# Optimization experiments

Hardware: AMD Instinct MI355X
Metric: run time of the kernel (lower is better)

Reference implementation:

```python
"""Hybrid bidirectional encoder block: parallel RG-LRU and windowed GQA mixers with sigmoid-gated merge.

Inputs:
  x: (BATCH, SEQ, D_MODEL) float32 residual stream.
  Per-layer parameters are stacked on a leading DEPTH axis.
Output: (BATCH, SEQ, D_MODEL).

Per layer:
  xn = RMSNorm(x)
  [u, g_lru, q, k, v, z_gate] = xn @ W_in               (single combined input projection)
  Mixer A: u -> centred depthwise conv (width 4) -> forward RG-LRU + backward RG-LRU (separate
           gate/decay params), summed, times gelu(g_lru)
  Mixer B: windowed GQA (|t-s| <= 128) with bidirectional ALiBi and a learned per-head sink logit,
           computed over banded 128-query blocks
  merge:   y = sigmoid(z_A) * y_A + sigmoid(z_B) * y_B ; x = x + y @ W_out
  x = x + SwiGLU(RMSNorm(x))
Final RMSNorm.
"""
import jax, jax.numpy as jnp
from jax import lax

D_MODEL = 1024
BATCH = 2
SEQ = 8192
DEPTH = 1

LRU_WIDTH = D_MODEL
LRU_HEADS = 16
LRU_BLOCK = LRU_WIDTH // LRU_HEADS
CONV_WIDTH = 4
CONV_LEFT = 2
RGLRU_C = 8.0
N_DIR = 2
N_HEADS = 16
N_KV_HEADS = 4
HEAD_DIM = 64
GROUP = N_HEADS // N_KV_HEADS
WINDOW = 128
BLOCK = 128
D_FF = ((8 * D_MODEL // 3 + 255) // 256) * 256
N_BRANCH = 2
Q_W = N_HEADS * HEAD_DIM
KV_W = N_KV_HEADS * HEAD_DIM
IN_W = 2 * LRU_WIDTH + Q_W + 2 * KV_W + N_BRANCH * D_MODEL
EPS = 1e-6
NEG_INF = -1e30


def rmsnorm(x, g):
    xf = x.astype(jnp.float32)
    y = xf * lax.rsqrt(jnp.mean(xf * xf, axis=-1, keepdims=True) + EPS)
    return (y * g.astype(jnp.float32)).astype(x.dtype)


def centred_depthwise_conv(u, w, b):
    s = u.shape[1]
    up = jnp.pad(u, ((0, 0), (CONV_LEFT, CONV_WIDTH - 1 - CONV_LEFT), (0, 0)))
    out = up[:, 0:s] * w[0]
    for k in range(1, CONV_WIDTH):
        out = out + up[:, k:k + s] * w[k]
    return out + b


def _linear_combine(left, right):
    a1, b1 = left
    a2, b2 = right
    return a1 * a2, a2 * b1 + b2


def rg_lru(u, lam, wa, ba, wx, bx, reverse):
    bsz, s, c = u.shape
    ub = u.reshape(bsz, s, LRU_HEADS, LRU_BLOCK)
    r = jax.nn.sigmoid(jnp.einsum("bshi,hij->bshj", ub, wa.astype(jnp.float32)).reshape(bsz, s, c) + ba.astype(jnp.float32))
    i = jax.nn.sigmoid(jnp.einsum("bshi,hij->bshj", ub, wx.astype(jnp.float32)).reshape(bsz, s, c) + bx.astype(jnp.float32))
    log_a = -RGLRU_C * r * jax.nn.softplus(-lam.astype(jnp.float32))
    a = jnp.exp(log_a)
    beta = jnp.sqrt(jnp.maximum(-jnp.expm1(2.0 * log_a), 0.0))
    _, h = lax.associative_scan(_linear_combine, (a, beta * (i * u)), axis=1, reverse=reverse)
    return h


def banded_alibi_sink_attention(q, k, v, sink):
    bsz, s = q.shape[0], q.shape[1]
    nb = s // BLOCK
    qb = (q.astype(jnp.float32) * (HEAD_DIM ** -0.5)).reshape(bsz, nb, BLOCK, N_KV_HEADS, GROUP, HEAD_DIM)

    def key_blocks(t):
        tp = jnp.pad(t.astype(jnp.float32), ((0, 0), (BLOCK, BLOCK), (0, 0), (0, 0)))
        tp = tp.reshape(bsz, nb + 2, BLOCK, N_KV_HEADS, HEAD_DIM)
        return jnp.concatenate([tp[:, j:j + nb] for j in range(3)], axis=2)

    kb = key_blocks(k)
    vb = key_blocks(v)
    scores = jnp.einsum("bnqkgd,bnskd->bnkgqs", qb, kb)

    q_loc = jnp.arange(BLOCK)
    k_loc = jnp.arange(3 * BLOCK)
    dist = q_loc[:, None] + BLOCK - k_loc[None, :]
    kpos = jnp.arange(nb)[:, None] * BLOCK - BLOCK + k_loc[None, :]
    valid = (jnp.abs(dist) <= WINDOW)[None] & ((kpos >= 0) & (kpos < s))[:, None, :]

    slopes = jnp.exp2(-8.0 * (jnp.arange(N_HEADS, dtype=jnp.float32) + 1.0) / N_HEADS)
    alibi = -slopes.reshape(N_KV_HEADS, GROUP, 1, 1) * jnp.abs(dist).astype(jnp.float32)
    scores = jnp.where(valid[None, :, None, None], scores + alibi, NEG_INF)

    sink_l = sink.astype(jnp.float32).reshape(1, 1, N_KV_HEADS, GROUP, 1, 1)
    m = jnp.maximum(jnp.max(scores, axis=-1, keepdims=True), sink_l)
    p = jnp.exp(scores - m)
    denom = jnp.sum(p, axis=-1, keepdims=True) + jnp.exp(sink_l - m)
    o = jnp.einsum("bnkgqs,bnskd->bnqkgd", p / denom, vb)
    return o.reshape(bsz, s, Q_W)


def setup_inputs(seed: int = 0) -> dict:
    key = jax.random.key(seed)
    ks = jax.random.split(key, 20)
    f32 = jnp.float32
    x = jax.random.normal(ks[0], (BATCH, SEQ, D_MODEL), f32)
    norm_mix_g = 1.0 + 0.05 * jax.random.normal(ks[1], (DEPTH, D_MODEL), f32)
    w_in = jax.random.normal(ks[2], (DEPTH, D_MODEL, IN_W), f32) * D_MODEL ** -0.5
    b_gate = 0.01 * jax.random.normal(ks[3], (DEPTH, N_BRANCH * D_MODEL), f32)
    conv_w = jax.random.normal(ks[4], (DEPTH, CONV_WIDTH, LRU_WIDTH), f32) * CONV_WIDTH ** -0.5
    conv_b = 0.01 * jax.random.normal(ks[5], (DEPTH, LRU_WIDTH), f32)
    u = jax.random.uniform(ks[6], (DEPTH, N_DIR, LRU_WIDTH), f32, minval=0.9, maxval=0.999)
    p = u ** (1.0 / RGLRU_C)
    lru_lambda = jnp.log(p) - jnp.log1p(-p)
    lru_wa = jax.random.normal(ks[7], (DEPTH, N_DIR, LRU_HEADS, LRU_BLOCK, LRU_BLOCK), f32) * LRU_BLOCK ** -0.5
    lru_ba = 0.01 * jax.random.normal(ks[8], (DEPTH, N_DIR, LRU_WIDTH), f32)
    lru_wx = jax.random.normal(ks[9], (DEPTH, N_DIR, LRU_HEADS, LRU_BLOCK, LRU_BLOCK), f32) * LRU_BLOCK ** -0.5
    lru_bx = 0.01 * jax.random.normal(ks[10], (DEPTH, N_DIR, LRU_WIDTH), f32)
    attn_sink = 0.5 * jax.random.normal(ks[11], (DEPTH, N_HEADS), f32)
    w_out = jax.random.normal(ks[12], (DEPTH, D_MODEL, D_MODEL), f32) * D_MODEL ** -0.5
    norm_ffn_g = 1.0 + 0.05 * jax.random.normal(ks[13], (DEPTH, D_MODEL), f32)
    w_ffn_in = jax.random.normal(ks[14], (DEPTH, D_MODEL, 2 * D_FF), f32) * D_MODEL ** -0.5
    w_ffn_out = jax.random.normal(ks[15], (DEPTH, D_FF, D_MODEL), f32) * D_FF ** -0.5
    norm_final_g = 1.0 + 0.05 * jax.random.normal(ks[16], (D_MODEL,), f32)
    return {"x": x, "norm_mix_g": norm_mix_g, "w_in": w_in, "b_gate": b_gate,
            "conv_w": conv_w, "conv_b": conv_b, "lru_lambda": lru_lambda,
            "lru_wa": lru_wa, "lru_ba": lru_ba, "lru_wx": lru_wx, "lru_bx": lru_bx,
            "attn_sink": attn_sink, "w_out": w_out, "norm_ffn_g": norm_ffn_g,
            "w_ffn_in": w_ffn_in, "w_ffn_out": w_ffn_out, "norm_final_g": norm_final_g}


def reference(x, norm_mix_g, w_in, b_gate, conv_w, conv_b, lru_lambda, lru_wa, lru_ba,
              lru_wx, lru_bx, attn_sink, w_out, norm_ffn_g, w_ffn_in, w_ffn_out, norm_final_g):
    bsz, s, _ = x.shape
    splits = [LRU_WIDTH, 2 * LRU_WIDTH, 2 * LRU_WIDTH + Q_W, 2 * LRU_WIDTH + Q_W + KV_W,
              2 * LRU_WIDTH + Q_W + 2 * KV_W]
    for l in range(DEPTH):
        xn = rmsnorm(x, norm_mix_g[l])
        proj = xn @ w_in[l]
        u, g_lru, q, k, v, z = jnp.split(proj, splits, axis=-1)

        uc = centred_depthwise_conv(u, conv_w[l], conv_b[l]).astype(jnp.float32)
        h_fwd = rg_lru(uc, lru_lambda[l, 0], lru_wa[l, 0], lru_ba[l, 0], lru_wx[l, 0], lru_bx[l, 0], False)
        h_bwd = rg_lru(uc, lru_lambda[l, 1], lru_wa[l, 1], lru_ba[l, 1], lru_wx[l, 1], lru_bx[l, 1], True)
        y_a = ((h_fwd + h_bwd) * jax.nn.gelu(g_lru.astype(jnp.float32))).astype(x.dtype)

        y_b = banded_alibi_sink_attention(
            q.reshape(bsz, s, N_HEADS, HEAD_DIM),
            k.reshape(bsz, s, N_KV_HEADS, HEAD_DIM),
            v.reshape(bsz, s, N_KV_HEADS, HEAD_DIM),
            attn_sink[l]).astype(x.dtype)

        gates = jax.nn.sigmoid(z + b_gate[l]).reshape(bsz, s, N_BRANCH, D_MODEL)
        merged = gates[:, :, 0] * y_a + gates[:, :, 1] * y_b
        x = x + merged @ w_out[l]

        xn2 = rmsnorm(x, norm_ffn_g[l])
        gu = xn2 @ w_ffn_in[l]
        ff_gate, ff_up = jnp.split(gu, [D_FF], axis=-1)
        x = x + (jax.nn.silu(ff_gate) * ff_up) @ w_ffn_out[l]
    return rmsnorm(x, norm_final_g)
```

## Files before the change

### kernel.hip

```cpp
#include <hip/hip_runtime.h>
#include <hip/hip_cooperative_groups.h>
#include <cstdio>
#include <cstdint>
namespace cg = cooperative_groups;
namespace pg8 {
#define PG8_LAS __attribute__((address_space(3)))
typedef unsigned short bf16_t;
typedef short bf16x8 __attribute__((ext_vector_type(8)));
typedef float f32x4 __attribute__((ext_vector_type(4)));
typedef unsigned u32x4 __attribute__((ext_vector_type(4)));
constexpr int BM = 256, BK = 64, HALF = 128, HTB = HALF * BK * 2  , STAGE_BYTES = 8 * HTB, NXCD = 8, WGM = 8;

__host__ __device__ __forceinline__ int lds_byte(int r, int c) { const int st = (r >> 4) * 2 + (c >> 5), rr = r & 15, cc = c & 31, ob = rr * 64 + cc * 2; return st * 1024 + (ob ^ (((ob >> 9) & 1) << 5)); }
__host__ __device__ __forceinline__ void stage_rc(int b, int& R, int& C) { const int st = b / 1024, sb = b % 1024, swz = sb ^ (((sb >> 9) & 1) << 5); R = (st >> 1) * 16 + swz / 64; C = (st & 1) * 32 + (swz % 64) / 2; }
__host__ __device__ __forceinline__ int perm32(int rho) { const int n = rho >> 4, i = rho & 15; return 8 * (i >> 2) + 4 * n + (i & 3); }

struct Unit { int pm, pn; };
struct Gemm { const bf16_t* A; const bf16_t* Bt; int M, N, K; };

struct StaticOrder {
    int nM, nN, nwg, G, c;
    __host__ __device__ void init(int M, int N, int G_, int c_) { nM = M / BM; nN = N / BM; nwg = nM * nN; G = G_; c = c_; }
    __host__ __device__ bool next(int i, Unit& u) const {
        const long L = (long)i * G + c; if (L >= nwg) return false;
// ... 10 lines not shown
constexpr float RMS_EPS = 1e-6f;
struct EpiProj {
    static constexpr bool PERM = true, AFTER_DRAIN = false;
    bf16_t* proj; bf16_t* vt; const float* ss; float qscale;
    __device__ __forceinline__ void operator()(const f32x4 (&acc)[2][2][4][2], const Unit& u, int wr, int wc, int fr, int fq) const {
        const int row0 = u.pm * BM + wr * 64 + fr, ct = wc * 32 + 8 * fq;
        const float sc = (u.pn >= 8 && u.pn < 12) ? qscale : 1.f;
        if (u.pn != 13) {
            bf16_t* base = proj + (size_t)u.pn * BM + ct;
#pragma unroll
            for (int ai = 0; ai < 2; ++ai)
#pragma unroll
                for (int m = 0; m < 4; ++m) { const int row = row0 + ai * HALF + m * 16; const float rs = rsqrtf(ss[row] * (1.0f / 1024.0f) + RMS_EPS) * sc;
#pragma unroll
                    for (int bj = 0; bj < 2; ++bj) { const f32x4 v0 = acc[ai][bj][m][0] * rs, v1 = acc[ai][bj][m][1] * rs;
                        u32x4 w; w.x = cvt_pk_bf16(v0[0], v0[1]); w.y = cvt_pk_bf16(v0[2], v0[3]); w.z = cvt_pk_bf16(v1[0], v1[1]); w.w = cvt_pk_bf16(v1[2], v1[3]);
                        *(u32x4*)(base + (size_t)row * 5632 + bj * HALF) = w; } }
        } else {
#pragma unroll
            for (int ai = 0; ai < 2; ++ai)
#pragma unroll
                for (int m = 0; m < 4; ++m) { const int row = row0 + ai * HALF + m * 16; const float rs = rsqrtf(ss[row] * (1.0f / 1024.0f) + RMS_EPS);
                    const int b = row >> 13, s = row & 8191;
#pragma unroll
                    for (int bj = 0; bj < 2; ++bj)
#pragma unroll
                        for (int n = 0; n < 2; ++n) { const f32x4 v = acc[ai][bj][m][n] * rs;
#pragma unroll
                            for (int e = 0; e < 4; ++e) { const int cidx = bj * HALF + ct + 4 * n + e, g = cidx >> 6, d = cidx & 63;
                                vt[(size_t)((b * 4 + g) * 64 + d) * 8192 + s] = (bf16_t)(cvt_pk_bf16(v[e], 0.f) & 0xffffu); } } }
        }
    }
};
struct EpiResid {
    static constexpr bool PERM = false, AFTER_DRAIN = false;
    const float* base; float* out; bf16_t* ob; float* ss;
    __device__ __forceinline__ void operator()(const f32x4 (&acc)[2][2][4][2], const Unit& u, int wr, int wc, int fr, int fq) const {
        const int col0 = u.pn * BM + wc * 32 + 4 * fq;
#pragma unroll
        for (int ai = 0; ai < 2; ++ai)
#pragma unroll
            for (int m = 0; m < 4; ++m) { const int row = u.pm * BM + ai * HALF + wr * 64 + m * 16 + fr; const size_t off = (size_t)row * 1024 + col0; float q = 0.f;
#pragma unroll
                for (int bj = 0; bj < 2; ++bj)
#pragma unroll
                    for (int n = 0; n < 2; ++n) { const size_t o_ = off + bj * HALF + n * 16; const f32x4 bs = *(const f32x4*)(base + o_); const f32x4 o = bs + acc[ai][bj][m][n];
                        *(f32x4*)(out + o_) = o; q += (o[0] * o[0] + o[1] * o[1]) + (o[2] * o[2] + o[3] * o[3]);
                        if (ob) { u32x2 w; w.x = cvt_pk_bf16(o[0], o[1]); w.y = cvt_pk_bf16(o[2], o[3]); *(u32x2*)(ob + o_) = w; } }
                q += __shfl_xor(q, 16); q += __shfl_xor(q, 32);
                if (fq == 0) atomicAdd(ss + row, q);
                if (m & 1) asm volatile("" ::: "memory"); }
    }
};
struct EpiSwiGLU {
    static constexpr bool PERM = true, AFTER_DRAIN = false;
    bf16_t* H; const float* ss;
    __device__ __forceinline__ void operator()(const f32x4 (&acc)[2][2][4][2], const Unit& u, int wr, int wc, int fr, int fq) const {
        const int row0 = u.pm * BM + wr * 64 + fr, col = u.pn * HALF + wc * 32 + 8 * fq;
#pragma unroll
        for (int ai = 0; ai < 2; ++ai)
#pragma unroll
            for (int m = 0; m < 4; ++m) { const int row = row0 + ai * HALF + m * 16; const float rs = rsqrtf(ss[row] * (1.0f / 1024.0f) + RMS_EPS);
                float hv[8];
#pragma unroll
                for (int n = 0; n < 2; ++n) { const f32x4 g = acc[ai][0][m][n] * rs, up = acc[ai][1][m][n] * rs;
#pragma unroll
                    for (int e = 0; e < 4; ++e) { const float sg = __builtin_amdgcn_rcpf(1.f + __builtin_amdgcn_exp2f(-1.4426950408889634f * g[e])); hv[4 * n + e] = g[e] * sg * up[e]; } }
                u32x4 w; w.x = cvt_pk_bf16(hv[0], hv[1]); w.y = cvt_pk_bf16(hv[2], hv[3]); w.z = cvt_pk_bf16(hv[4], hv[5]); w.w = cvt_pk_bf16(hv[6], hv[7]);
                *(u32x4*)(H + (size_t)row * 2816 + col) = w; }
    }
};
template <class Epi, class Sched, bool ALIGN_EPI = false, bool SP2 = false>
__device__ __forceinline__ void gemm_phase(PG8_LAS unsigned char* lds, const Gemm g, const Sched& S, const Epi& E) {
    const int tid = threadIdx.x, wid = __builtin_amdgcn_readfirstlane(tid >> 6), lane = tid & 63, wr = wid >> 2, wc = wid & 3, fr = lane & 15, fq = lane >> 4;
    const int K = g.K, nt = K / BK;
    unsigned voffA[2], voffB[2];
#pragma unroll
    for (int i = 0; i < 2; ++i) { int R, C; stage_rc(tid * 16 + i * 8192, R, C); const int Rb = Epi::PERM ? ((R & ~31) + perm32(R & 31)) : R;
        voffA[i] = (unsigned)(R * K + C) * 2u; voffB[i] = (unsigned)(Rb * K + C) * 2u; }
    const size_t kstep = (size_t)(BK * 2);
    const size_t hstep = (size_t)HALF * K * 2;
// ... 182 lines not shown

__device__ __forceinline__ void xcd_barrier(const XcdBarrier& b) {
    asm volatile("s_waitcnt vmcnt(0)" ::: "memory");
    __syncthreads();
    if (threadIdx.x == 0) {
        unsigned* bar = b.bar;
        __builtin_amdgcn_s_waitcnt(0);
        unsigned nloc = b.st[0], nx = b.st[1];
        if (nloc == 0u) { xcd_barrier_complete(bar, b.x, nloc, nx); b.st[0] = nloc; b.st[1] = nx; }
        const unsigned old = xb_add(&bar[XB_XSUB(b.x)], 1u);
        const unsigned gen = old / nloc;
        if (old + 1u == (gen + 1u) * nloc) {
            __builtin_amdgcn_fence(__ATOMIC_RELEASE, "agent");
            asm volatile("s_waitcnt vmcnt(0)" ::: "memory");
            const unsigned og = xb_add(&bar[XB_TOP], 1u);
            const unsigned tg = og / nx;
            if (og + 1u == (tg + 1u) * nx) xb_add(&bar[XB_TOPGEN], 1u);
            else XB_SPIN(xb_ld(&bar[XB_TOPGEN]) == tg, bar);
            __builtin_amdgcn_fence(__ATOMIC_ACQUIRE, "agent");
            xb_add(&bar[XB_XGEN(b.x)], 1u);
            asm volatile("s_waitcnt vmcnt(0)" ::: "memory");
        } else {
            XB_SPIN(xb_ld(&bar[XB_XGEN(b.x)]) == gen, bar);
            __builtin_amdgcn_fence(__ATOMIC_ACQUIRE, "agent");
            asm volatile("s_waitcnt vmcnt(0)" ::: "memory");
        }
    }
    __syncthreads();
}

template <int MODE>
__device__ __forceinline__ void transpose_item(const float* W, int K, int N, const float* gk, bf16* WT, LAS float* scr, int item, int lane) {
    const int nblk = N / 32, kb = item / nblk, nb = item % nblk, k0 = 64 * kb, n0 = 32 * nb;
#pragma unroll 8
    for (int i = 0; i < 32; ++i) { const int kk = 2 * i + (lane >> 5); float w = W[(size_t)(k0 + kk) * N + n0 + (lane & 31)]; if (gk) w *= gk[k0 + kk]; scr[kk * 33 + (lane & 31)] = w; }
    asm volatile("s_waitcnt lgkmcnt(0)" ::: "memory");
    const int c = lane & 7;
#pragma unroll
    for (int j = 0; j < 4; ++j) { const int n = (lane >> 3) + 8 * j; const LAS float* s = scr + (8 * c) * 33 + n;
        u32x4 o; o.x = pkbf(s[0 * 33], s[1 * 33]); o.y = pkbf(s[2 * 33], s[3 * 33]); o.z = pkbf(s[4 * 33], s[5 * 33]); o.w = pkbf(s[6 * 33], s[7 * 33]);
        const int nn = n0 + n; int drow = nn;
        if (MODE == 1) drow = (nn < DFF) ? ((nn >> 7) * 256 + (nn & 127)) : (((nn - DFF) >> 7) * 256 + 128 + ((nn - DFF) & 127));
        *(u32x4*)(WT + (size_t)drow * K + k0 + 8 * c) = o; }
    asm volatile("s_waitcnt lgkmcnt(0)" ::: "memory");
}

constexpr int KS_OFF = 0, KS_PITCH = 144, VTS_OFF = 320 * KS_PITCH, VTS_PITCH = 656;
__device__ __forceinline__ int crow(int r, int hi) { return (r & 3) + 8 * (r >> 2) + 4 * hi; }
__device__ __forceinline__ void attn_unit(LAS unsigned char* lds, bf16* proj, const bf16* vt, const float* sink, int b, int g, int qb, int tid) {
    const int lane = tid & 63, wave = __builtin_amdgcn_readfirstlane(tid >> 6), r32 = lane & 31, hi = lane >> 5;
    const int q0 = 64 * qb, kb = q0 - 128; const size_t rowbase = (size_t)b * S_;
    for (int id = tid; id < 2560; id += NTHR) { const int kr = id >> 3, c = id & 7, s = kb + kr; u32x4 v = {0u, 0u, 0u, 0u};
        if (s >= 0 && s < S_) v = *(const u32x4*)(proj + (rowbase + s) * INW + 3072 + 64 * g + 8 * c);
        *(LAS u32x4*)(lds + KS_OFF + kr * KS_PITCH + c * 16) = v; }
    for (int id = tid; id < 2560; id += NTHR) { const int d = id / 40, c = id - 40 * d, s = kb + 8 * c; u32x4 v = {0u, 0u, 0u, 0u};
        if (s >= 0 && s < S_) v = *(const u32x4*)(vt + (size_t)((b * 4 + g) * 64 + d) * S_ + s);
        *(LAS u32x4*)(lds + VTS_OFF + d * VTS_PITCH + c * 16) = v; }
    const int hh = 4 * g + (wave >> 1), qh = wave & 1, t = q0 + 32 * qh + r32;
    bf16* qp = proj + (rowbase + t) * INW + 2048 + 64 * hh;
    bf16x8 qf[4];
#pragma unroll
    for (int ds = 0; ds < 4; ++ds) qf[ds] = *(const bf16x8*)(qp + 16 * ds + 8 * hi);
    const float slope2 = exp2f(-0.5f * (float)(hh + 1)) * LOG2E, sink2 = sink[hh] * LOG2E;
    __syncthreads();
    float m = sink2, l = (hi == 0) ? 1.f : 0.f;
    f32x16 o0, o1;
#pragma unroll
    for (int i = 0; i < 16; ++i) { o0[i] = 0.f; o1[i] = 0.f; }
    for (int j = 0; j < 9; ++j) {
        const int kt = 32 * qh + 32 * j;
        f32x16 p;
#pragma unroll
        for (int i = 0; i < 16; ++i) p[i] = 0.f;
#pragma unroll
        for (int ds = 0; ds < 4; ++ds) { const bf16x8 kf = *(const LAS bf16x8*)(lds + KS_OFF + (kt + r32) * KS_PITCH + 32 * ds + 16 * hi);
            p = __builtin_amdgcn_mfma_f32_32x32x16_bf16(kf, qf[ds], p, 0, 0, 0); }
        float mx = -1e30f;
#pragma unroll
        for (int i = 0; i < 16; ++i) { const int kk = crow(i, hi), dist = r32 + 128 - 32 * j - kk, sa = kb + kt + kk;
            const bool valid = (dist <= 128) && (dist >= -128) && (sa >= 0) && (sa < S_);
            const float sc = valid ? (p[i] - slope2 * fabsf((float)dist)) : -1e30f; p[i] = sc; mx = fmaxf(mx, sc); }
        mx = fmaxf(mx, __shfl_xor(mx, 32));
        const float mnew = fmaxf(m, mx), alpha = ex2(m - mnew); m = mnew;
        float rs = 0.f;
#pragma unroll
        for (int i = 0; i < 16; ++i) { p[i] = ex2(p[i] - mnew); rs += p[i]; }
        l = l * alpha + rs;
#pragma unroll
        for (int i = 0; i < 16; ++i) { o0[i] *= alpha; o1[i] *= alpha; }
        u32x4 w0, w1;
        w0.x = pkbf(p[0], p[1]); w0.y = pkbf(p[2], p[3]); w0.z = pkbf(p[4], p[5]); w0.w = pkbf(p[6], p[7]);
        w1.x = pkbf(p[8], p[9]); w1.y = pkbf(p[10], p[11]); w1.z = pkbf(p[12], p[13]); w1.w = pkbf(p[14], p[15]);
        const bf16x8 pb0 = __builtin_bit_cast(bf16x8, w0), pb1 = __builtin_bit_cast(bf16x8, w1);
#pragma unroll
        for (int s = 0; s < 2; ++s) {
            const LAS unsigned char* vp = lds + VTS_OFF + r32 * VTS_PITCH + 2 * (kt + 16 * s + 4 * hi);
            u32x2 a0 = *(const LAS u32x2*)(vp), a1 = *(const LAS u32x2*)(vp + 16);
            u32x2 c0 = *(const LAS u32x2*)(vp + 32 * VTS_PITCH), c1 = *(const LAS u32x2*)(vp + 32 * VTS_PITCH + 16);
            u32x4 va = {a0.x, a0.y, a1.x, a1.y}, vc = {c0.x, c0.y, c1.x, c1.y};
            o0 = __builtin_amdgcn_mfma_f32_32x32x16_bf16(__builtin_bit_cast(bf16x8, va), s == 0 ? pb0 : pb1, o0, 0, 0, 0);
            o1 = __builtin_amdgcn_mfma_f32_32x32x16_bf16(__builtin_bit_cast(bf16x8, vc), s == 0 ? pb0 : pb1, o1, 0, 0, 0);
        }
    }
    l += __shfl_xor(l, 32);
    const float inv = 1.f / l;
#pragma unroll
    for (int g4 = 0; g4 < 4; ++g4) {
        u32x2 w; w.x = pkbf(o0[4 * g4] * inv, o0[4 * g4 + 1] * inv); w.y = pkbf(o0[4 * g4 + 2] * inv, o0[4 * g4 + 3] * inv);
        *(u32x2*)(qp + 8 * g4 + 4 * hi) = w;
        u32x2 w2; w2.x = pkbf(o1[4 * g4] * inv, o1[4 * g4 + 1] * inv); w2.y = pkbf(o1[4 * g4 + 2] * inv, o1[4 * g4 + 3] * inv);
        *(u32x2*)(qp + 32 + 8 * g4 + 4 * hi) = w2;
    }
    __syncthreads();
}

constexpr int SU_OFF = 0, SUCB_OFF = 16896, SUCB_PITCH = 144, SUCF_OFF = 35328, SAGG_OFF = 68608, SCAR_OFF = 76800, SBG_OFF = 80896, SCW_OFF = 81408, SWG_OFF = 82688;
template <bool PASS2>
__device__ __forceinline__ void scan_run(LAS unsigned char* lds, const bf16* proj, const bf16* wg, const float* conv_w, const float* conv_b, const float* lam, const float* lba, const float* lbx,
                                         const float* b_gate, f32x4* cagg, bf16* merged, int b, int h, int j0, int tid) {
    const int lane = tid & 63, wave = __builtin_amdgcn_readfirstlane(tid >> 6), cg_ = wave & 3, th = wave >> 2, c16 = lane & 15, q = lane >> 4;
    const size_t rowbase = (size_t)b * S_;
    u32x4 pu[3];
#define SC_LOAD_U(jj) do { _Pragma("unroll") for (int k_ = 0; k_ < 3; ++k_) { const int id_ = tid + NTHR * k_; pu[k_] = (u32x4){0u, 0u, 0u, 0u}; \
        if (id_ < 131 * 8) { const int rr_ = id_ >> 3, c_ = id_ & 7, t_ = (jj) * 128 - 2 + rr_; if (t_ >= 0 && t_ < S_) pu[k_] = *(const u32x4*)(proj + (rowbase + t_) * INW + 64 * h + 8 * c_); } } } while (0)
#define SC_STORE_U() do { _Pragma("unroll") for (int k_ = 0; k_ < 3; ++k_) { const int id_ = tid + NTHR * k_; if (id_ < 131 * 8) *(LAS u32x4*)(lds + SU_OFF + (id_ >> 3) * 128 + (id_ & 7) * 16) = pu[k_]; } } while (0)
    SC_LOAD_U(j0);
#pragma unroll
    for (int k = 0; k < 4; ++k) { const int id = tid + NTHR * k; *(LAS u32x4*)(lds + SWG_OFF + id * 16) = *(const u32x4*)(wg + (size_t)h * 16384 + id * 8); }
    const int ch = 16 * cg_ + c16, gch = 64 * h + ch;
    float ba_[2], bx_[2], sp8[2];
#pragma unroll
    for (int d = 0; d < 2; ++d) { ba_[d] = -LOG2E * lba[d * 1024 + gch]; bx_[d] = -LOG2E * lbx[d * 1024 + gch]; const float z = -lam[d * 1024 + gch]; sp8[d] = 8.f * (fmaxf(z, 0.f) + log1pf(expf(-fabsf(z)))); }
    const int cp = tid & 31, tg = tid >> 5;
    const int c8 = tid & 7;
    if (tid < 64) { LAS float* cw = (LAS float*)(lds + SCW_OFF);
#pragma unroll
        for (int k = 0; k < 4; ++k) cw[k * 64 + tid] = conv_w[k * 1024 + 64 * h + tid];
        cw[4 * 64 + tid] = conv_b[64 * h + tid];
        if (PASS2) { LAS float* bg = (LAS float*)(lds + SBG_OFF); bg[tid] = -LOG2E * b_gate[64 * h + tid]; bg[64 + tid] = -LOG2E * b_gate[1024 + 64 * h + tid]; } }
    if (PASS2) {
        if (wave == 0) { float H = 0.f; LAS float* car = (LAS float*)(lds + SCAR_OFF);
#pragma unroll 8
            for (int jj = 0; jj < j0 + 8; ++jj) { if (jj >= j0) car[(jj - j0) * 128 + lane] = H; const f32x4 v = cagg[(size_t)(b * 64 + jj) * 1024 + 64 * h + lane]; H = v[0] * H + v[1]; } }
        if (wave == 1) { float H = 0.f; LAS float* car = (LAS float*)(lds + SCAR_OFF);
#pragma unroll 8
            for (int jj = 63; jj >= j0; --jj) { if (jj < j0 + 8) car[(jj - j0) * 128 + 64 + lane] = H; const f32x4 v = cagg[(size_t)(b * 64 + jj) * 1024 + 64 * h + lane]; H = v[2] * H + v[3]; } }
// ... 103 lines not shown

struct Params { const float* in[17]; float* out; unsigned char* ws; int ph_lo, ph_hi, cg_seams, pad; };
enum { I_X = 0, I_GMIX, I_WIN, I_BGATE, I_CONVW, I_CONVB, I_LAM, I_WA, I_BA, I_WX, I_BX, I_SINK, I_WOUT, I_GFFN, I_WFFI, I_WFFO, I_GFIN };

__global__ void __launch_bounds__(NTHR, 2) fwd_kernel(Params P) {
    extern __shared__ __attribute__((aligned(16))) unsigned char lds_raw[];
    LAS unsigned char* lds = (LAS unsigned char*)lds_raw;
    const int tid = threadIdx.x, lane = tid & 63, wave = __builtin_amdgcn_readfirstlane(tid >> 6);
    const int G = gridDim.x, blk = blockIdx.x;
    unsigned char* ws = P.ws;
    bf16* Win_t = (bf16*)(ws + WS_WIN); bf16* Wffi_t = (bf16*)(ws + WS_WFFI); bf16* Wout_t = (bf16*)(ws + WS_WOUT); bf16* Wffo_t = (bf16*)(ws + WS_WFFO); bf16* WG = (bf16*)(ws + WS_WG);
    float* ss0 = (float*)(ws + WS_SS); float* ss1 = ss0 + M_; float* ss2 = ss1 + M_;
    f32x4* cagg = (f32x4*)(ws + WS_CAGG); bf16* VT = (bf16*)(ws + WS_VT); bf16* XB = (bf16*)(ws + WS_XB); bf16* MERGED = XB;
    bf16* PROJ = (bf16*)(ws + WS_PROJ); bf16* X1B = (bf16*)(ws + WS_X1B); bf16* HB = (bf16*)(ws + WS_H);
    const int lo = P.ph_lo, hi = P.ph_hi;
    volatile LAS unsigned* bst = (volatile LAS unsigned*)(lds + 131072 + 64);
    if (tid < 2) bst[tid] = 0u;
    __syncthreads();
    XcdBarrier bar = xcd_barrier_post((unsigned*)(ws + WS_BAR), bst);
#define IN(k) (lo <= (k) && (k) < hi)
#define SEAM(k) do { if (IN(k) && IN((k) + 1)) { if (P.cg_seams) cg::this_grid().sync(); else xcd_barrier(bar); } } while (0)

    if (IN(0)) {
        LAS float* scr = (LAS float*)(lds + wave * 16384);
        const int gw = blk * NWAVES + wave, NGW = G * NWAVES;
        constexpr int I_A = (D_ / 64) * (INW / 32), I_B = I_A, I_C = (D_ / 64) * (D_ / 32), I_D = (DFF / 64) * (D_ / 32), NITEMS = I_A + I_B + I_C + I_D;
        for (int it = gw; it < NITEMS; it += NGW) {
            int r = it;
            if (r < I_A) { transpose_item<0>(P.in[I_WIN], D_, INW, P.in[I_GMIX], Win_t, scr, r, lane); continue; } r -= I_A;
            if (r < I_B) { transpose_item<1>(P.in[I_WFFI], D_, INW, P.in[I_GFFN], Wffi_t, scr, r, lane); continue; } r -= I_B;
            if (r < I_C) { transpose_item<0>(P.in[I_WOUT], D_, D_, nullptr, Wout_t, scr, r, lane); continue; } r -= I_C;
            transpose_item<0>(P.in[I_WFFO], DFF, D_, nullptr, Wffo_t, scr, r, lane);
        }
        for (int m = gw; m < M_; m += NGW) { const f32x4* xr = (const f32x4*)(P.in[I_X] + (size_t)m * D_) + lane; f32x4 v[4]; float s = 0.f;
#pragma unroll
            for (int jx = 0; jx < 4; ++jx) { v[jx] = xr[64 * jx]; s += (v[jx][0] * v[jx][0] + v[jx][1] * v[jx][1]) + (v[jx][2] * v[jx][2] + v[jx][3] * v[jx][3]); }
            s = wave_sum(s); if (lane == 0) ss0[m] = s;
            u32x2* o8 = (u32x2*)(XB + (size_t)m * D_) + lane;
#pragma unroll
            for (int jx = 0; jx < 4; ++jx) { u32x2 w; w.x = pkbf(v[jx][0], v[jx][1]); w.y = pkbf(v[jx][2], v[jx][3]); o8[64 * jx] = w; } }
        for (int i = blk * NTHR + tid; i < 2 * M_; i += G * NTHR) ss1[i] = 0.f;
        for (int f = blk * NTHR + tid; f < 16 * 4 * 4 * 2 * 64; f += G * NTHR) { const int ln = f & 63, ks = (f >> 6) & 1, n = (f >> 7) & 3, cgx = (f >> 9) & 3, hh = f >> 11;
            const float* src = ((n & 1) ? P.in[I_WX] : P.in[I_WA]) + (size_t)(((n >> 1) * 16 + hh) * 64) * 64; const int col = 16 * cgx + (ln & 15), k0 = 32 * ks + 8 * (ln >> 4);
            u32x4 w; w.x = pkbf(src[(k0 + 0) * 64 + col], src[(k0 + 1) * 64 + col]); w.y = pkbf(src[(k0 + 2) * 64 + col], src[(k0 + 3) * 64 + col]);
            w.z = pkbf(src[(k0 + 4) * 64 + col], src[(k0 + 5) * 64 + col]); w.w = pkbf(src[(k0 + 6) * 64 + col], src[(k0 + 7) * 64 + col]);
            *(u32x4*)(WG + (size_t)f * 8) = w; }
    }
    SEAM(0);
    if (IN(1)) {
        pg8::Gemm g{XB, Win_t, M_, INW, D_}; pg8::StaticOrder S; S.init(M_, INW, G, blk);
        pg8::EpiProj E{PROJ, VT, ss0, QSCALE};
        pg8::gemm_phase<pg8::EpiProj, pg8::StaticOrder, true, true>(lds, g, S, E);
    }
    SEAM(1);
    if (IN(2)) {
        for (int u = blk; u < 1024; u += G) { const int g = u & 3, rest = u >> 2; attn_unit(lds, PROJ, VT, P.in[I_SINK], rest >> 7, g, rest & 127, tid); }
        for (int rr = blk; rr < 256; rr += G) { const int b = rr >> 7, h = (rr >> 3) & 15, run = rr & 7;
            scan_run<false>(lds, PROJ, WG, P.in[I_CONVW], P.in[I_CONVB], P.in[I_LAM], P.in[I_BA], P.in[I_BX], P.in[I_BGATE], cagg, MERGED, b, h, 8 * run, tid); }
    }
    SEAM(2);
    if (IN(3)) {
        for (int rr = blk; rr < 256; rr += G) { const int b = rr >> 7, h = (rr >> 3) & 15, run = rr & 7;
            __syncthreads();
            scan_run<true>(lds, PROJ, WG, P.in[I_CONVW], P.in[I_CONVB], P.in[I_LAM], P.in[I_BA], P.in[I_BX], P.in[I_BGATE], cagg, MERGED, b, h, 8 * run, tid); }
    }
    SEAM(3);
    if (IN(4)) {
        pg8::Gemm g{MERGED, Wout_t, M_, D_, D_}; pg8::StaticOrder S; S.init(M_, D_, G, blk);
        pg8::EpiResid E{P.in[I_X], P.out, X1B, ss1};
        pg8::gemm_phase<pg8::EpiResid, pg8::StaticOrder, true, true>(lds, g, S, E);
    }
    SEAM(4);
    if (IN(5)) {
        pg8::Gemm g{X1B, Wffi_t, M_, INW, D_}; pg8::StaticOrder S; S.init(M_, INW, G, blk);
        pg8::EpiSwiGLU E{HB, ss1};
        pg8::gemm_phase<pg8::EpiSwiGLU, pg8::StaticOrder, true, true>(lds, g, S, E);
    }
    SEAM(5);
    if (IN(6)) {
        pg8::Gemm g{HB, Wffo_t, M_, D_, DFF}; pg8::StaticOrder S; S.init(M_, D_, G, blk);
        pg8::EpiResid E{P.out, P.out, nullptr, ss2};
        pg8::gemm_phase<pg8::EpiResid, pg8::StaticOrder, true, true>(lds, g, S, E);
    }
    SEAM(6);
    if (IN(7)) {
        const int gw = blk * NWAVES + wave, NGW = G * NWAVES;
        f32x4 gf[4];
#pragma unroll
        for (int jx = 0; jx < 4; ++jx) gf[jx] = ((const f32x4*)P.in[I_GFIN])[lane + 64 * jx];
        for (int m = gw; m < M_; m += NGW) { f32x4* xr = (f32x4*)(P.out + (size_t)m * D_) + lane; const float rs = rsqrtf(ss2[m] * (1.0f / 1024.0f) + 1e-6f);
#pragma unroll
            for (int jx = 0; jx < 4; ++jx) { f32x4 v = xr[64 * jx]; xr[64 * jx] = v * rs * gf[jx]; } }
    }
#undef IN
#undef SEAM
}

extern "C" void kernel_launch(void* const* d_in, const int* in_sizes, int n_in, void* d_out, int out_size, void* d_ws, size_t ws_size, hipStream_t stream) {
    static int grid = 0;
    if (grid == 0) {
        if (n_in != 17 || out_size != M_ * D_ || ws_size < WS_END) { fprintf(stderr, "kernel_launch: unexpected problem (n_in %d, out %d, ws %zu)\n", n_in, out_size, ws_size); grid = -1; return; }
        int dev = 0, cus = 0, per_cu = 0;
        if (hipGetDevice(&dev) != hipSuccess || hipDeviceGetAttribute(&cus, hipDeviceAttributeMultiprocessorCount, dev) != hipSuccess) { grid = -1; return; }
        if (hipFuncSetAttribute((const void*)fwd_kernel, hipFuncAttributeMaxDynamicSharedMemorySize, LDS_BYTES) != hipSuccess) { fprintf(stderr, "kernel_launch: hipFuncSetAttribute failed\n"); grid = -1; return; }
        if (hipOccupancyMaxActiveBlocksPerMultiprocessor(&per_cu, (const void*)fwd_kernel, NTHR, LDS_BYTES) != hipSuccess || per_cu < 1) { fprintf(stderr, "kernel_launch: occupancy query says %d blocks/CU\n", per_cu); grid = -1; return; }
        grid = cus;
    }
    if (grid < 0) return;
    if (hipMemsetAsync((char*)d_ws + WS_BAR, 0, BAR_BYTES, stream) != hipSuccess) { fprintf(stderr, "kernel_launch: memset failed\n"); return; }
    Params p{};
    for (int i = 0; i < 17; ++i) p.in[i] = (const float*)d_in[i];
    p.out = (float*)d_out; p.ws = (unsigned char*)d_ws;
#if MK_LAUNCHES == 1
    p.ph_lo = 0; p.ph_hi = NPH; p.cg_seams = 0;
    void* args[] = {&p};
// ... 7 lines not shown
```

Before: 845.6 us.

## Prefetch attention units, specialize interior ALiBi tiles, keep mid-residual in bf16

The attention phase becomes a persistent loop that loads the next unit's K, V and Q tiles into registers while the current unit computes. Interior key tiles fold the ALiBi bias algebraically into the MFMA accumulator init instead of masking each element, and the output rescale is skipped when no lane's running max changed. The post-attention residual is now written only as bf16, and the FFN-out epilogue reads that bf16 copy instead of an fp32 round trip, which adds rounding to the residual stream. Weight-transpose loads and the initial RMSNorm row pass are also vectorized and batched.

```diff
diff --git a/kernel.hip b/kernel.hip
--- a/kernel.hip
+++ b/kernel.hip
@@ -66,9 +66,9 @@
         }
     }
 };
-struct EpiResid {
+template <int MODE> struct EpiResid {
     static constexpr bool PERM = false, AFTER_DRAIN = false;
-    const float* base; float* out; bf16_t* ob; float* ss;
+    const float* basef; const bf16_t* baseb; float* out; bf16_t* ob; float* ss;
     __device__ __forceinline__ void operator()(const f32x4 (&acc)[2][2][4][2], const Unit& u, int wr, int wc, int fr, int fq) const {
         const int col0 = u.pn * BM + wc * 32 + 4 * fq;
 #pragma unroll
@@ -78,9 +78,13 @@
 #pragma unroll
                 for (int bj = 0; bj < 2; ++bj)
 #pragma unroll
-                    for (int n = 0; n < 2; ++n) { const size_t o_ = off + bj * HALF + n * 16; const f32x4 bs = *(const f32x4*)(base + o_); const f32x4 o = bs + acc[ai][bj][m][n];
-                        *(f32x4*)(out + o_) = o; q += (o[0] * o[0] + o[1] * o[1]) + (o[2] * o[2] + o[3] * o[3]);
-                        if (ob) { u32x2 w; w.x = cvt_pk_bf16(o[0], o[1]); w.y = cvt_pk_bf16(o[2], o[3]); *(u32x2*)(ob + o_) = w; } }
+                    for (int n = 0; n < 2; ++n) { const size_t o_ = off + bj * HALF + n * 16; f32x4 bs;
+                        if (MODE == 0) bs = *(const f32x4*)(basef + o_);
+                        else { const u32x2 w = *(const u32x2*)(baseb + o_); bs = (f32x4){__uint_as_float(w.x << 16), __uint_as_float(w.x & 0xffff0000u), __uint_as_float(w.y << 16), __uint_as_float(w.y & 0xffff0000u)}; }
+                        const f32x4 o = bs + acc[ai][bj][m][n];
+                        q += (o[0] * o[0] + o[1] * o[1]) + (o[2] * o[2] + o[3] * o[3]);
+                        if (MODE == 0) { u32x2 w; w.x = cvt_pk_bf16(o[0], o[1]); w.y = cvt_pk_bf16(o[2], o[3]); *(u32x2*)(ob + o_) = w; }
+                        else *(f32x4*)(out + o_) = o; }
                 q += __shfl_xor(q, 16); q += __shfl_xor(q, 32);
                 if (fq == 0) atomicAdd(ss + row, q);
                 if (m & 1) asm volatile("" ::: "memory"); }
@@ -329,8 +333,12 @@
 template <int MODE>
 __device__ __forceinline__ void transpose_item(const float* W, int K, int N, const float* gk, bf16* WT, LAS float* scr, int item, int lane) {
     const int nblk = N / 32, kb = item / nblk, nb = item % nblk, k0 = 64 * kb, n0 = 32 * nb;
-#pragma unroll 8
-    for (int i = 0; i < 32; ++i) { const int kk = 2 * i + (lane >> 5); float w = W[(size_t)(k0 + kk) * N + n0 + (lane & 31)]; if (gk) w *= gk[k0 + kk]; scr[kk * 33 + (lane & 31)] = w; }
+    { f32x4 v[8]; const int kr = lane >> 3, c4 = lane & 7;
+#pragma unroll
+      for (int i = 0; i < 8; ++i) v[i] = *(const f32x4*)(W + (size_t)(k0 + 8 * i + kr) * N + n0 + 4 * c4);
+#pragma unroll
+      for (int i = 0; i < 8; ++i) { const int kk = 8 * i + kr; f32x4 w = v[i]; if (gk) w = w * gk[k0 + kk];
+          LAS float* d = scr + kk * 33 + 4 * c4; d[0] = w[0]; d[1] = w[1]; d[2] = w[2]; d[3] = w[3]; } }
     asm volatile("s_waitcnt lgkmcnt(0)" ::: "memory");
     const int c = lane & 7;
 #pragma unroll
@@ -344,71 +352,114 @@
 
 constexpr int KS_OFF = 0, KS_PITCH = 144, VTS_OFF = 320 * KS_PITCH, VTS_PITCH = 656;
 __device__ __forceinline__ int crow(int r, int hi) { return (r & 3) + 8 * (r >> 2) + 4 * hi; }
-__device__ __forceinline__ void attn_unit(LAS unsigned char* lds, bf16* proj, const bf16* vt, const float* sink, int b, int g, int qb, int tid) {
-    const int lane = tid & 63, wave = __builtin_amdgcn_readfirstlane(tid >> 6), r32 = lane & 31, hi = lane >> 5;
-    const int q0 = 64 * qb, kb = q0 - 128; const size_t rowbase = (size_t)b * S_;
-    for (int id = tid; id < 2560; id += NTHR) { const int kr = id >> 3, c = id & 7, s = kb + kr; u32x4 v = {0u, 0u, 0u, 0u};
-        if (s >= 0 && s < S_) v = *(const u32x4*)(proj + (rowbase + s) * INW + 3072 + 64 * g + 8 * c);
-        *(LAS u32x4*)(lds + KS_OFF + kr * KS_PITCH + c * 16) = v; }
-    for (int id = tid; id < 2560; id += NTHR) { const int d = id / 40, c = id - 40 * d, s = kb + 8 * c; u32x4 v = {0u, 0u, 0u, 0u};
-        if (s >= 0 && s < S_) v = *(const u32x4*)(vt + (size_t)((b * 4 + g) * 64 + d) * S_ + s);
-        *(LAS u32x4*)(lds + VTS_OFF + d * VTS_PITCH + c * 16) = v; }
-    const int hh = 4 * g + (wave >> 1), qh = wave & 1, t = q0 + 32 * qh + r32;
-    bf16* qp = proj + (rowbase + t) * INW + 2048 + 64 * hh;
-    bf16x8 qf[4];
-#pragma unroll
-    for (int ds = 0; ds < 4; ++ds) qf[ds] = *(const bf16x8*)(qp + 16 * ds + 8 * hi);
-    const float slope2 = exp2f(-0.5f * (float)(hh + 1)) * LOG2E, sink2 = sink[hh] * LOG2E;
-    __syncthreads();
-    float m = sink2, l = (hi == 0) ? 1.f : 0.f;
-    f32x16 o0, o1;
-#pragma unroll
-    for (int i = 0; i < 16; ++i) { o0[i] = 0.f; o1[i] = 0.f; }
-    for (int j = 0; j < 9; ++j) {
-        const int kt = 32 * qh + 32 * j;
-        f32x16 p;
+template <int MODE>
+__device__ __forceinline__ void attn_tile(LAS unsigned char* lds, int kt, int j, int kb, int r32, int hi, const bf16x8 (&qf)[4], const f32x16& skp, float slope2, float r32f,
+                                          float& m, float& l, f32x16& o0, f32x16& o1) {
+    f32x16 p;
+    if (MODE == 0) {
 #pragma unroll
         for (int i = 0; i < 16; ++i) p[i] = 0.f;
-#pragma unroll
-        for (int ds = 0; ds < 4; ++ds) { const bf16x8 kf = *(const LAS bf16x8*)(lds + KS_OFF + (kt + r32) * KS_PITCH + 32 * ds + 16 * hi);
-            p = __builtin_amdgcn_mfma_f32_32x32x16_bf16(kf, qf[ds], p, 0, 0, 0); }
-        float mx = -1e30f;
-#pragma unroll
-        for (int i = 0; i < 16; ++i) { const int kk = crow(i, hi), dist = r32 + 128 - 32 * j - kk, sa = kb + kt + kk;
+    } else if (MODE == 1) p = skp;
+    else {
+#pragma unroll
+        for (int i = 0; i < 16; ++i) p[i] = -skp[i];
+    }
+#pragma unroll
+    for (int ds = 0; ds < 4; ++ds) { const bf16x8 kf = *(const LAS bf16x8*)(lds + KS_OFF + (kt + r32) * KS_PITCH + 32 * ds + 16 * hi);
+        p = __builtin_amdgcn_mfma_f32_32x32x16_bf16(kf, qf[ds], p, 0, 0, 0); }
+    float mx = -1e30f, off;
+    if (MODE == 0) {
+        int rv = r32, hv = hi; asm volatile("" : "+v"(rv), "+v"(hv));
+#pragma unroll
+        for (int i = 0; i < 16; ++i) { const int kk = crow(i, hv), dist = rv + 128 - 32 * j - kk, sa = kb + kt + kk;
             const bool valid = (dist <= 128) && (dist >= -128) && (sa >= 0) && (sa < S_);
             const float sc = valid ? (p[i] - slope2 * fabsf((float)dist)) : -1e30f; p[i] = sc; mx = fmaxf(mx, sc); }
         mx = fmaxf(mx, __shfl_xor(mx, 32));
-        const float mnew = fmaxf(m, mx), alpha = ex2(m - mnew); m = mnew;
-        float rs = 0.f;
-#pragma unroll
-        for (int i = 0; i < 16; ++i) { p[i] = ex2(p[i] - mnew); rs += p[i]; }
-        l = l * alpha + rs;
+        off = 0.f;
+    } else {
+#pragma unroll
+        for (int i = 0; i < 16; ++i) mx = fmaxf(mx, p[i]);
+        mx = fmaxf(mx, __shfl_xor(mx, 32));
+        const float cj = slope2 * (float)(128 - 32 * j);
+        const float base = (MODE == 1) ? -(cj + r32f) : (cj + r32f);
+        mx += base; off = base;
+    }
+    const float mnew = fmaxf(m, mx), alpha = ex2(m - mnew), sub = mnew - off;
+    float rs = 0.f;
+#pragma unroll
+    for (int i = 0; i < 16; ++i) { p[i] = ex2(p[i] - sub); rs += p[i]; }
+    l = l * alpha + rs;
+    if (__builtin_amdgcn_ballot_w64(mnew > m) != 0ull) {
 #pragma unroll
         for (int i = 0; i < 16; ++i) { o0[i] *= alpha; o1[i] *= alpha; }
-        u32x4 w0, w1;
-        w0.x = pkbf(p[0], p[1]); w0.y = pkbf(p[2], p[3]); w0.z = pkbf(p[4], p[5]); w0.w = pkbf(p[6], p[7]);
-        w1.x = pkbf(p[8], p[9]); w1.y = pkbf(p[10], p[11]); w1.z = pkbf(p[12], p[13]); w1.w = pkbf(p[14], p[15]);
-        const bf16x8 pb0 = __builtin_bit_cast(bf16x8, w0), pb1 = __builtin_bit_cast(bf16x8, w1);
-#pragma unroll
-        for (int s = 0; s < 2; ++s) {
-            const LAS unsigned char* vp = lds + VTS_OFF + r32 * VTS_PITCH + 2 * (kt + 16 * s + 4 * hi);
-            u32x2 a0 = *(const LAS u32x2*)(vp), a1 = *(const LAS u32x2*)(vp + 16);
-            u32x2 c0 = *(const LAS u32x2*)(vp + 32 * VTS_PITCH), c1 = *(const LAS u32x2*)(vp + 32 * VTS_PITCH + 16);
-            u32x4 va = {a0.x, a0.y, a1.x, a1.y}, vc = {c0.x, c0.y, c1.x, c1.y};
-            o0 = __builtin_amdgcn_mfma_f32_32x32x16_bf16(__builtin_bit_cast(bf16x8, va), s == 0 ? pb0 : pb1, o0, 0, 0, 0);
-            o1 = __builtin_amdgcn_mfma_f32_32x32x16_bf16(__builtin_bit_cast(bf16x8, vc), s == 0 ? pb0 : pb1, o1, 0, 0, 0);
+    }
+    m = mnew;
+    u32x4 w0, w1;
+    w0.x = pkbf(p[0], p[1]); w0.y = pkbf(p[2], p[3]); w0.z = pkbf(p[4], p[5]); w0.w = pkbf(p[6], p[7]);
+    w1.x = pkbf(p[8], p[9]); w1.y = pkbf(p[10], p[11]); w1.z = pkbf(p[12], p[13]); w1.w = pkbf(p[14], p[15]);
+    const bf16x8 pb0 = __builtin_bit_cast(bf16x8, w0), pb1 = __builtin_bit_cast(bf16x8, w1);
+#pragma unroll
+    for (int s = 0; s < 2; ++s) {
+        const LAS unsigned char* vp = lds + VTS_OFF + r32 * VTS_PITCH + 2 * (kt + 16 * s + 4 * hi);
+        const u32x2 a0 = *(const LAS u32x2*)(vp), a1 = *(const LAS u32x2*)(vp + 16);
+        const u32x2 c0 = *(const LAS u32x2*)(vp + 32 * VTS_PITCH), c1 = *(const LAS u32x2*)(vp + 32 * VTS_PITCH + 16);
+        const u32x4 va = {a0.x, a0.y, a1.x, a1.y}, vc = {c0.x, c0.y, c1.x, c1.y};
+        o0 = __builtin_amdgcn_mfma_f32_32x32x16_bf16(__builtin_bit_cast(bf16x8, va), s == 0 ? pb0 : pb1, o0, 0, 0, 0);
+        o1 = __builtin_amdgcn_mfma_f32_32x32x16_bf16(__builtin_bit_cast(bf16x8, vc), s == 0 ? pb0 : pb1, o1, 0, 0, 0);
+    }
+}
+__device__ __forceinline__ void attn_phase(LAS unsigned char* lds, bf16* proj, const bf16* vt, const float* sink, int blk, int G, int tid) {
+    const int lane = tid & 63, wave = __builtin_amdgcn_readfirstlane(tid >> 6), r32 = lane & 31, hi = lane >> 5, qh = wave & 1;
+    u32x4 pk[5], pv[5]; bf16x8 qn[4];
+#define AT_LOAD(u_) do { const int g_ = (u_) & 3, rest_ = (u_) >> 2, qb_ = rest_ & 127, b_ = rest_ >> 7, kb_ = 64 * qb_ - 128; const size_t rb_ = (size_t)b_ * S_; \
+        int tv_ = tid; asm volatile("" : "+v"(tv_)); \
+        _Pragma("unroll") for (int k_ = 0; k_ < 5; ++k_) { const int id_ = tv_ + NTHR * k_; const int kr_ = id_ >> 3, c_ = id_ & 7, s_ = kb_ + kr_; pk[k_] = (u32x4){0u, 0u, 0u, 0u}; \
+            if (s_ >= 0 && s_ < S_) pk[k_] = *(const u32x4*)(proj + (rb_ + s_) * INW + 3072 + 64 * g_ + 8 * c_); \
+            const int d_ = id_ / 40, c2_ = id_ - 40 * d_, s2_ = kb_ + 8 * c2_; pv[k_] = (u32x4){0u, 0u, 0u, 0u}; \
+            if (s2_ >= 0 && s2_ < S_) pv[k_] = *(const u32x4*)(vt + (size_t)((b_ * 4 + g_) * 64 + d_) * S_ + s2_); } \
+        const bf16* qp_ = proj + (rb_ + 64 * qb_ + 32 * qh + r32) * INW + 2048 + 64 * (4 * g_ + (wave >> 1)); \
+        _Pragma("unroll") for (int ds_ = 0; ds_ < 4; ++ds_) qn[ds_] = *(const bf16x8*)(qp_ + 16 * ds_ + 8 * hi); } while (0)
+    if (blk < 1024) AT_LOAD(blk);
+    for (int u = blk; u < 1024; u += G) {
+        const int g = u & 3, rest = u >> 2, qb = rest & 127, b = rest >> 7, q0 = 64 * qb, kb = q0 - 128; const size_t rowbase = (size_t)b * S_;
+        int tv = tid; asm volatile("" : "+v"(tv));
+#pragma unroll
+        for (int k = 0; k < 5; ++k) { const int id = tv + NTHR * k; *(LAS u32x4*)(lds + KS_OFF + (id >> 3) * KS_PITCH + (id & 7) * 16) = pk[k];
+            const int d = id / 40, c2 = id - 40 * d; *(LAS u32x4*)(lds + VTS_OFF + d * VTS_PITCH + c2 * 16) = pv[k]; }
+        bf16x8 qf[4];
+#pragma unroll
+        for (int ds = 0; ds < 4; ++ds) qf[ds] = qn[ds];
+        if (u + G < 1024) AT_LOAD(u + G);
+        const int hh = 4 * g + (wave >> 1), t = q0 + 32 * qh + r32;
+        bf16* qp = proj + (rowbase + t) * INW + 2048 + 64 * hh;
+        const float slope2 = exp2f(-0.5f * (float)(hh + 1)) * LOG2E, sink2 = sink[hh] * LOG2E, r32f = slope2 * (float)r32;
+        f32x16 skp;
+#pragma unroll
+        for (int i = 0; i < 16; ++i) skp[i] = slope2 * (float)crow(i, hi);
+        __syncthreads();
+        float m = sink2, l = (hi == 0) ? 1.f : 0.f;
+        f32x16 o0, o1;
+#pragma unroll
+        for (int i = 0; i < 16; ++i) { o0[i] = 0.f; o1[i] = 0.f; }
+        const bool interior = (kb >= 0) && (kb + 320 <= S_);
+        for (int j = 0; j < 9; ++j) {
+            const int kt = 32 * qh + 32 * j;
+            if (interior && j >= 1 && j <= 3) attn_tile<1>(lds, kt, j, kb, r32, hi, qf, skp, slope2, r32f, m, l, o0, o1);
+            else if (interior && j >= 5 && j <= 7) attn_tile<2>(lds, kt, j, kb, r32, hi, qf, skp, slope2, r32f, m, l, o0, o1);
+            else attn_tile<0>(lds, kt, j, kb, r32, hi, qf, skp, slope2, r32f, m, l, o0, o1);
         }
-    }
-    l += __shfl_xor(l, 32);
-    const float inv = 1.f / l;
-#pragma unroll
-    for (int g4 = 0; g4 < 4; ++g4) {
-        u32x2 w; w.x = pkbf(o0[4 * g4] * inv, o0[4 * g4 + 1] * inv); w.y = pkbf(o0[4 * g4 + 2] * inv, o0[4 * g4 + 3] * inv);
-        *(u32x2*)(qp + 8 * g4 + 4 * hi) = w;
-        u32x2 w2; w2.x = pkbf(o1[4 * g4] * inv, o1[4 * g4 + 1] * inv); w2.y = pkbf(o1[4 * g4 + 2] * inv, o1[4 * g4 + 3] * inv);
-        *(u32x2*)(qp + 32 + 8 * g4 + 4 * hi) = w2;
-    }
-    __syncthreads();
+        l += __shfl_xor(l, 32);
+        const float inv = 1.f / l;
+#pragma unroll
+        for (int g4 = 0; g4 < 4; ++g4) {
+            u32x2 w; w.x = pkbf(o0[4 * g4] * inv, o0[4 * g4 + 1] * inv); w.y = pkbf(o0[4 * g4 + 2] * inv, o0[4 * g4 + 3] * inv);
+            *(u32x2*)(qp + 8 * g4 + 4 * hi) = w;
+            u32x2 w2; w2.x = pkbf(o1[4 * g4] * inv, o1[4 * g4 + 1] * inv); w2.y = pkbf(o1[4 * g4 + 2] * inv, o1[4 * g4 + 3] * inv);
+            *(u32x2*)(qp + 32 + 8 * g4 + 4 * hi) = w2;
+        }
+        __syncthreads();
+    }
+#undef AT_LOAD
 }
 
 constexpr int SU_OFF = 0, SUCB_OFF = 16896, SUCB_PITCH = 144, SUCF_OFF = 35328, SAGG_OFF = 68608, SCAR_OFF = 76800, SBG_OFF = 80896, SCW_OFF = 81408, SWG_OFF = 82688;
@@ -578,13 +629,19 @@
             if (r < I_C) { transpose_item<0>(P.in[I_WOUT], D_, D_, nullptr, Wout_t, scr, r, lane); continue; } r -= I_C;
             transpose_item<0>(P.in[I_WFFO], DFF, D_, nullptr, Wffo_t, scr, r, lane);
         }
-        for (int m = gw; m < M_; m += NGW) { const f32x4* xr = (const f32x4*)(P.in[I_X] + (size_t)m * D_) + lane; f32x4 v[4]; float s = 0.f;
-#pragma unroll
-            for (int jx = 0; jx < 4; ++jx) { v[jx] = xr[64 * jx]; s += (v[jx][0] * v[jx][0] + v[jx][1] * v[jx][1]) + (v[jx][2] * v[jx][2] + v[jx][3] * v[jx][3]); }
-            s = wave_sum(s); if (lane == 0) ss0[m] = s;
-            u32x2* o8 = (u32x2*)(XB + (size_t)m * D_) + lane;
-#pragma unroll
-            for (int jx = 0; jx < 4; ++jx) { u32x2 w; w.x = pkbf(v[jx][0], v[jx][1]); w.y = pkbf(v[jx][2], v[jx][3]); o8[64 * jx] = w; } }
+        for (int m0 = gw; m0 < M_; m0 += 2 * NGW) { f32x4 v[2][4];
+#pragma unroll
+            for (int rr = 0; rr < 2; ++rr) { const int m = m0 + rr * NGW; if (m < M_) { const f32x4* xr = (const f32x4*)(P.in[I_X] + (size_t)m * D_) + lane;
+#pragma unroll
+                for (int jx = 0; jx < 4; ++jx) v[rr][jx] = xr[64 * jx]; } }
+#pragma unroll
+            for (int rr = 0; rr < 2; ++rr) { const int m = m0 + rr * NGW; if (m < M_) { float s = 0.f;
+#pragma unroll
+                for (int jx = 0; jx < 4; ++jx) s += (v[rr][jx][0] * v[rr][jx][0] + v[rr][jx][1] * v[rr][jx][1]) + (v[rr][jx][2] * v[rr][jx][2] + v[rr][jx][3] * v[rr][jx][3]);
+                s = wave_sum(s); if (lane == 0) ss0[m] = s;
+                u32x2* o8 = (u32x2*)(XB + (size_t)m * D_) + lane;
+#pragma unroll
+                for (int jx = 0; jx < 4; ++jx) { u32x2 w; w.x = pkbf(v[rr][jx][0], v[rr][jx][1]); w.y = pkbf(v[rr][jx][2], v[rr][jx][3]); o8[64 * jx] = w; } } } }
         for (int i = blk * NTHR + tid; i < 2 * M_; i += G * NTHR) ss1[i] = 0.f;
         for (int f = blk * NTHR + tid; f < 16 * 4 * 4 * 2 * 64; f += G * NTHR) { const int ln = f & 63, ks = (f >> 6) & 1, n = (f >> 7) & 3, cgx = (f >> 9) & 3, hh = f >> 11;
             const float* src = ((n & 1) ? P.in[I_WX] : P.in[I_WA]) + (size_t)(((n >> 1) * 16 + hh) * 64) * 64; const int col = 16 * cgx + (ln & 15), k0 = 32 * ks + 8 * (ln >> 4);
@@ -600,7 +657,7 @@
     }
     SEAM(1);
     if (IN(2)) {
-        for (int u = blk; u < 1024; u += G) { const int g = u & 3, rest = u >> 2; attn_unit(lds, PROJ, VT, P.in[I_SINK], rest >> 7, g, rest & 127, tid); }
+        attn_phase(lds, PROJ, VT, P.in[I_SINK], blk, G, tid);
         for (int rr = blk; rr < 256; rr += G) { const int b = rr >> 7, h = (rr >> 3) & 15, run = rr & 7;
             scan_run<false>(lds, PROJ, WG, P.in[I_CONVW], P.in[I_CONVB], P.in[I_LAM], P.in[I_BA], P.in[I_BX], P.in[I_BGATE], cagg, MERGED, b, h, 8 * run, tid); }
     }
@@ -613,8 +670,8 @@
     SEAM(3);
     if (IN(4)) {
         pg8::Gemm g{MERGED, Wout_t, M_, D_, D_}; pg8::StaticOrder S; S.init(M_, D_, G, blk);
-        pg8::EpiResid E{P.in[I_X], P.out, X1B, ss1};
-        pg8::gemm_phase<pg8::EpiResid, pg8::StaticOrder, true, true>(lds, g, S, E);
+        pg8::EpiResid<0> E{P.in[I_X], nullptr, nullptr, X1B, ss1};
+        pg8::gemm_phase<pg8::EpiResid<0>, pg8::StaticOrder, true, true>(lds, g, S, E);
     }
     SEAM(4);
     if (IN(5)) {
@@ -625,8 +682,8 @@
     SEAM(5);
     if (IN(6)) {
         pg8::Gemm g{HB, Wffo_t, M_, D_, DFF}; pg8::StaticOrder S; S.init(M_, D_, G, blk);
-        pg8::EpiResid E{P.out, P.out, nullptr, ss2};
-        pg8::gemm_phase<pg8::EpiResid, pg8::StaticOrder, true, true>(lds, g, S, E);
+        pg8::EpiResid<1> E{nullptr, X1B, P.out, nullptr, ss2};
+        pg8::gemm_phase<pg8::EpiResid<1>, pg8::StaticOrder, true, true>(lds, g, S, E);
     }
     SEAM(6);
     if (IN(7)) {
```

Result: faster. 773.4 us (-8.5%).
